# Performance work log

Hardware: AMD Instinct MI355X
Metric: run time of the kernel (lower is better)

Reference implementation:

```python
"""Hybrid bidirectional encoder trunk: DEPTH layers of a macaron block whose token mixing
runs three mixers in parallel head groups (Hymba-style) on one normalised input.

Per layer:
  x <- x + 1/2 * SwiGLU(RMSNorm(x))
  h  = RMSNorm(x);  u = h @ W_in   (single combined projection, columns partitioned)
     group A (256 ch): Conformer conv module   GLU -> depthwise conv(31, centred) -> LayerNorm -> swish -> pointwise
     group B (256 ch): multi-scale pooling      4 x 64 ch, centred mean over 2/4/8/16 positions minus token, per-group linear, per-channel scale
     group C (512 ch): 2-D neighbourhood attn   8 heads x 64, QK-RMSNorm, min(8,ROWS) x 16 clamped window on a 64-wide grid, 2-D relative bias
  x <- x + W_out @ concat(A, B, C)
  x <- x + 1/2 * SwiGLU(RMSNorm(x))

Inputs: x (BATCH, SEQ, D_MODEL) float32 plus per-layer parameters stacked on a leading DEPTH axis.
Output: (BATCH, SEQ, D_MODEL).
"""
import jax, jax.numpy as jnp
from jax import lax
import numpy as np

D_MODEL = 1024
BATCH = 8
SEQ = 4096
DEPTH = 2

D_MIX = D_MODEL
CONV_W = D_MIX // 4
POOL_W = D_MIX // 4
ATTN_W = D_MIX - CONV_W - POOL_W
HEAD_DIM = 64
N_HEADS = ATTN_W // HEAD_DIM
CONV_K = 31
POOL_WINDOWS = (2, 4, 8, 16)
N_POOL_GROUPS = len(POOL_WINDOWS)
POOL_GROUP = POOL_W // N_POOL_GROUPS
GRID_W = 64
WIN_R_MAX = 8
WIN_C = 16
Q_COLS = WIN_C
K_COLS = 2 * WIN_C
D_FF = ((8 * D_MODEL // 3 + 127) // 128) * 128
IN_W = 2 * CONV_W + POOL_W + 3 * ATTN_W
EPS = 1e-6
NEG = -1e30


def rmsnorm(x, g):
    x32 = x.astype(jnp.float32)
    y = x32 * lax.rsqrt(jnp.mean(x32 * x32, axis=-1, keepdims=True) + EPS)
    return (y * g.astype(jnp.float32)).astype(x.dtype)


def layernorm(x, g, b):
    x32 = x.astype(jnp.float32)
    mu = jnp.mean(x32, axis=-1, keepdims=True)
    var = jnp.mean(jnp.square(x32 - mu), axis=-1, keepdims=True)
    y = (x32 - mu) * lax.rsqrt(var + EPS)
    return (y * g.astype(jnp.float32) + b.astype(jnp.float32)).astype(x.dtype)


def swiglu(h, w_gate, w_up, w_down):
    return (jax.nn.silu(h @ w_gate) * (h @ w_up)) @ w_down


def conv_module(a, gate, dw, dw_b, ln_g, ln_b, pw):
    u = a * jax.nn.sigmoid(gate)
    u = lax.conv_general_dilated(
        u, dw[:, None, :], window_strides=(1,),
        padding=[(CONV_K // 2, CONV_K // 2)],
        dimension_numbers=('NWC', 'WIO', 'NWC'),
        feature_group_count=u.shape[-1]) + dw_b
    u = jax.nn.silu(layernorm(u, ln_g, ln_b))
    return u @ pw


def pool_mixer(p, w_group, scale):
    b, s, _ = p.shape
    pg = p.reshape(b, s, N_POOL_GROUPS, POOL_GROUP)
    csum = jnp.concatenate(
        [jnp.zeros((b, 1, N_POOL_GROUPS, POOL_GROUP), jnp.float32),
         jnp.cumsum(pg.astype(jnp.float32), axis=1)], axis=1)
    t = jnp.arange(s)
    means = []
    for gi, w in enumerate(POOL_WINDOWS):
        lo = jnp.clip(t - w // 2, 0, s)
        hi = jnp.clip(t - w // 2 + w, 0, s)
        win_sum = csum[:, hi, gi] - csum[:, lo, gi]
        means.append(win_sum / (hi - lo).astype(jnp.float32)[:, None])
    pooled = jnp.stack(means, axis=2)
    mixed = (pooled - pg.astype(jnp.float32)).astype(p.dtype)
    y = jnp.einsum('bsgc,gcd->bsgd', mixed, w_group).reshape(b, s, POOL_W)
    return y * scale


def _column_blocks():
    n_cb = GRID_W // Q_COLS
    qcol = np.arange(GRID_W).reshape(n_cb, Q_COLS)
    kstart = np.clip(np.arange(n_cb) * Q_COLS - WIN_C // 2, 0, GRID_W - K_COLS)
    kcol = kstart[:, None] + np.arange(K_COLS)
    c0 = np.clip(qcol - WIN_C // 2, 0, GRID_W - WIN_C)
    valid = (kcol[:, None, :] >= c0[:, :, None]) & (kcol[:, None, :] < c0[:, :, None] + WIN_C)
    dc_idx = np.clip(kcol[:, None, :] - qcol[:, :, None] + WIN_C - 1, 0, 2 * WIN_C - 2)
    return kcol, valid, dc_idx


def neighbourhood_attention(q, k, v, rpb):
    b, s, h, d = q.shape
    rows = s // GRID_W
    kr = min(WIN_R_MAX, rows)
    kcol, valid, dc_idx = _column_blocks()
    n_cb = kcol.shape[0]
    qg = q.reshape(b, rows, n_cb, Q_COLS, h, d).transpose(1, 0, 4, 2, 3, 5)
    kg = k.reshape(b, rows, GRID_W, h, d).transpose(0, 3, 1, 2, 4)
    vg = v.reshape(b, rows, GRID_W, h, d).transpose(0, 3, 1, 2, 4)
    scale = HEAD_DIM ** -0.5
    mask = jnp.asarray(valid)[:, :, None, :]

    def one_row(args):
        q_r, r = args
        r0 = jnp.clip(r - kr // 2, 0, rows - kr)
        k_blk = lax.dynamic_slice_in_dim(kg, r0, kr, axis=2)[:, :, :, kcol]
        v_blk = lax.dynamic_slice_in_dim(vg, r0, kr, axis=2)[:, :, :, kcol]
        sc = jnp.einsum('bhnqd,bhinjd->bhnqij', q_r.astype(jnp.float32),
                        k_blk.astype(jnp.float32)) * scale
        dr_idx = r0 + jnp.arange(kr) - r + WIN_R_MAX - 1
        bias = jnp.take(rpb, dr_idx, axis=1)[:, :, dc_idx]
        bias = bias.transpose(0, 2, 3, 1, 4).astype(jnp.float32)
        sc = jnp.where(mask, sc + bias, NEG)
        p = jax.nn.softmax(sc.reshape(b, h, n_cb, Q_COLS, kr * K_COLS), axis=-1).reshape(sc.shape)
        return jnp.einsum('bhnqij,bhinjd->bhnqd', p.astype(v_blk.dtype), v_blk)

    out = lax.map(one_row, (qg, jnp.arange(rows)))
    return out.transpose(1, 0, 3, 4, 2, 5).reshape(b, s, h * d)


def setup_inputs(seed: int = 0) -> dict:
    key = jax.random.key(seed)
    ks = jax.random.split(key, 24)
    f32 = jnp.float32

    def nrm(k, shape, scale):
        return jax.random.normal(k, shape, f32) * scale

    def gain(k, shape):
        return 1.0 + 0.05 * jax.random.normal(k, shape, f32)

    L = DEPTH
    return {
        'x': jax.random.normal(ks[0], (BATCH, SEQ, D_MODEL), f32),
        'ffn1_norm': gain(ks[1], (L, D_MODEL)),
        'ffn1_gate': nrm(ks[2], (L, D_MODEL, D_FF), D_MODEL ** -0.5),
        'ffn1_up': nrm(ks[3], (L, D_MODEL, D_FF), D_MODEL ** -0.5),
        'ffn1_down': nrm(ks[4], (L, D_FF, D_MODEL), D_FF ** -0.5),
        'mix_norm': gain(ks[5], (L, D_MODEL)),
        'w_in': nrm(ks[6], (L, D_MODEL, IN_W), D_MODEL ** -0.5),
        'conv_dw': nrm(ks[7], (L, CONV_K, CONV_W), CONV_K ** -0.5),
        'conv_dw_b': nrm(ks[8], (L, CONV_W), 0.02),
        'conv_ln_g': gain(ks[9], (L, CONV_W)),
        'conv_ln_b': nrm(ks[10], (L, CONV_W), 0.02),
        'conv_pw': nrm(ks[11], (L, CONV_W, CONV_W), CONV_W ** -0.5),
        'pool_w': nrm(ks[12], (L, N_POOL_GROUPS, POOL_GROUP, POOL_GROUP), POOL_GROUP ** -0.5),
        'pool_scale': gain(ks[13], (L, POOL_W)),
        'q_norm': gain(ks[14], (L, HEAD_DIM)),
        'k_norm': gain(ks[15], (L, HEAD_DIM)),
        'rpb': nrm(ks[16], (L, N_HEADS, 2 * WIN_R_MAX - 1, 2 * WIN_C - 1), 0.1),
        'w_out': nrm(ks[17], (L, D_MIX, D_MODEL), D_MIX ** -0.5),
        'ffn2_norm': gain(ks[18], (L, D_MODEL)),
        'ffn2_gate': nrm(ks[19], (L, D_MODEL, D_FF), D_MODEL ** -0.5),
        'ffn2_up': nrm(ks[20], (L, D_MODEL, D_FF), D_MODEL ** -0.5),
        'ffn2_down': nrm(ks[21], (L, D_FF, D_MODEL), D_FF ** -0.5),
    }


def reference(x, ffn1_norm, ffn1_gate, ffn1_up, ffn1_down, mix_norm, w_in,
              conv_dw, conv_dw_b, conv_ln_g, conv_ln_b, conv_pw, pool_w, pool_scale,
              q_norm, k_norm, rpb, w_out, ffn2_norm, ffn2_gate, ffn2_up, ffn2_down):
    b, s, _ = x.shape
    splits = np.cumsum([CONV_W, CONV_W, POOL_W, ATTN_W, ATTN_W])
    for l in range(DEPTH):
        x = x + 0.5 * swiglu(rmsnorm(x, ffn1_norm[l]), ffn1_gate[l], ffn1_up[l], ffn1_down[l])
        h = rmsnorm(x, mix_norm[l])
        u = h @ w_in[l]
        c_a, c_g, p_in, q, k, v = jnp.split(u, splits, axis=-1)
        c_out = conv_module(c_a, c_g, conv_dw[l], conv_dw_b[l], conv_ln_g[l], conv_ln_b[l], conv_pw[l])
        p_out = pool_mixer(p_in, pool_w[l], pool_scale[l])
        q = rmsnorm(q.reshape(b, s, N_HEADS, HEAD_DIM), q_norm[l])
        k = rmsnorm(k.reshape(b, s, N_HEADS, HEAD_DIM), k_norm[l])
        v = v.reshape(b, s, N_HEADS, HEAD_DIM)
        a_out = neighbourhood_attention(q, k, v, rpb[l])
        x = x + jnp.concatenate([c_out, p_out, a_out], axis=-1) @ w_out[l]
        x = x + 0.5 * swiglu(rmsnorm(x, ffn2_norm[l]), ffn2_gate[l], ffn2_up[l], ffn2_down[l])
    return x
```

## Files before the change

### kernel.hip

```cpp
#include <hip/hip_runtime.h>
#include <hip/hip_cooperative_groups.h>
#include <cstdio>
#include <cstdint>
namespace cg = cooperative_groups;
namespace pg8 {
#define PG8_LAS __attribute__((address_space(3)))
typedef unsigned short bf16_t;
typedef short bf16x8 __attribute__((ext_vector_type(8)));
typedef float f32x4 __attribute__((ext_vector_type(4)));
typedef unsigned u32x4 __attribute__((ext_vector_type(4)));
constexpr int BM = 256, BK = 64, HALF = 128, HTB = HALF * BK * 2  , STAGE_BYTES = 8 * HTB, NXCD = 8, WGM = 8;

__host__ __device__ __forceinline__ int lds_byte(int r, int c) { const int st = (r >> 4) * 2 + (c >> 5), rr = r & 15, cc = c & 31, ob = rr * 64 + cc * 2; return st * 1024 + (ob ^ (((ob >> 9) & 1) << 5)); }
__host__ __device__ __forceinline__ void stage_rc(int b, int& R, int& C) { const int st = b / 1024, sb = b % 1024, swz = sb ^ (((sb >> 9) & 1) << 5); R = (st >> 1) * 16 + swz / 64; C = (st & 1) * 32 + (swz % 64) / 2; }
__host__ __device__ __forceinline__ int perm32(int rho) { const int n = rho >> 4, i = rho & 15; return 8 * (i >> 2) + 4 * n + (i & 3); }

struct Unit { int pm, pn; };
struct Gemm { const bf16_t* A; const bf16_t* Bt; int M, N, K; };

struct StaticOrder {
    int nM, nN, nwg, G, c;
    __host__ __device__ void init(int M, int N, int G_, int c_) { nM = M / BM; nN = N / BM; nwg = nM * nN; G = G_; c = c_; }
    __host__ __device__ bool next(int i, Unit& u) const {
        const long L = (long)i * G + c; if (L >= nwg) return false;
        int wgid = (int)L; { const int q = nwg / NXCD, r = nwg % NXCD, xcd = wgid % NXCD, off = wgid / NXCD; wgid = (xcd < r ? xcd * (q + 1) : r * (q + 1) + (xcd - r) * q) + off; }
        const int nig = WGM * nN, gid = wgid / nig, fm = gid * WGM, gsz = (nM - fm) < WGM ? (nM - fm) : WGM;
        u.pm = fm + ((wgid % nig) % gsz); u.pn = (wgid % nig) / gsz; return true;
    }
    __device__ __forceinline__ void a_ready(const Unit&) const {}
    __device__ __forceinline__ void done(const Unit&) const {}
};

__device__ __forceinline__ unsigned cvt_pk_bf16(float lo, float hi) { unsigned r; asm volatile("v_cvt_pk_bf16_f32 %0, %1, %2" : "=v"(r) : "v"(lo), "v"(hi)); return r; }
typedef float f32x2 __attribute__((ext_vector_type(2)));
constexpr float NORM_EPS = 1e-6f;
__device__ __forceinline__ float fsigmoid(float x) { return __builtin_amdgcn_rcpf(1.0f + __expf(-x)); }
__device__ __forceinline__ float row_rstd(const float* ss, int row) { return rsqrtf(ss[row] * (1.0f / 1024.0f) + NORM_EPS); }

struct EpiSwiglu {
    static constexpr bool PERM = true, AFTER_DRAIN = false;
    bf16_t* H; int ldh; const float* ss;
    __device__ __forceinline__ void operator()(const f32x4 (&acc)[2][2][4][2], const Unit& u, int wr, int wc, int fr, int fq) const {
        const int row0 = u.pm * BM + wr * 64 + fr, col0 = u.pn * HALF + wc * 32 + 8 * fq;
#pragma unroll
        for (int ai = 0; ai < 2; ++ai)
#pragma unroll
            for (int m = 0; m < 4; ++m) { const int row = row0 + ai * HALF + m * 16; const float rs = row_rstd(ss, row);
                float h[8];
#pragma unroll
                for (int n = 0; n < 2; ++n)
#pragma unroll
                    for (int e = 0; e < 4; ++e) { const float g = acc[ai][0][m][n][e] * rs, up = acc[ai][1][m][n][e] * rs; h[4 * n + e] = g * fsigmoid(g) * up; }
                u32x4 w; w.x = cvt_pk_bf16(h[0], h[1]); w.y = cvt_pk_bf16(h[2], h[3]); w.z = cvt_pk_bf16(h[4], h[5]); w.w = cvt_pk_bf16(h[6], h[7]);
                *(u32x4*)(H + (size_t)row * ldh + col0) = w; }
    }
};
struct EpiResid {
    static constexpr bool PERM = true, AFTER_DRAIN = false;
    const float* base; float* out; bf16_t* xb; float* ssn; float alpha;
    __device__ __forceinline__ void operator()(const f32x4 (&acc)[2][2][4][2], const Unit& u, int wr, int wc, int fr, int fq) const {
        const int row0 = u.pm * BM + wr * 64 + fr, col0 = u.pn * BM + wc * 32 + 8 * fq;
#pragma unroll
        for (int ai = 0; ai < 2; ++ai)
#pragma unroll
            for (int m = 0; m < 4; ++m) { const int row = row0 + ai * HALF + m * 16; float part = 0.f;
#pragma unroll
                for (int bj = 0; bj < 2; ++bj) { const size_t off = (size_t)row * 1024 + col0 + bj * HALF;
                    const f32x4 b0 = *(const f32x4*)(base + off), b1 = *(const f32x4*)(base + off + 4);
                    const f32x4 o0 = b0 + acc[ai][bj][m][0] * alpha, o1 = b1 + acc[ai][bj][m][1] * alpha;
                    *(f32x4*)(out + off) = o0; *(f32x4*)(out + off + 4) = o1;
                    if (ssn) { u32x4 w; w.x = cvt_pk_bf16(o0[0], o0[1]); w.y = cvt_pk_bf16(o0[2], o0[3]); w.z = cvt_pk_bf16(o1[0], o1[1]); w.w = cvt_pk_bf16(o1[2], o1[3]);
                        *(u32x4*)(xb + off) = w;
                        part += (o0[0] * o0[0] + o0[1] * o0[1]) + (o0[2] * o0[2] + o0[3] * o0[3]) + (o1[0] * o1[0] + o1[1] * o1[1]) + (o1[2] * o1[2] + o1[3] * o1[3]); } }
                if (ssn) { part += __shfl_xor(part, 16); part += __shfl_xor(part, 32); if (fq == 0) unsafeAtomicAdd(ssn + row, part); } }
    }
};
struct EpiWin {
    static constexpr bool PERM = true, AFTER_DRAIN = false;
    bf16_t *CU, *P, *Q, *Kq; const float* ss; const float *qg, *kg;
    __device__ __forceinline__ void operator()(const f32x4 (&acc)[2][2][4][2], const Unit& u, int wr, int wc, int fr, int fq) const {
        const int row0 = u.pm * BM + wr * 64 + fr, pn = u.pn;
        if (pn < 2) {
#pragma unroll
            for (int ai = 0; ai < 2; ++ai)
#pragma unroll
                for (int m = 0; m < 4; ++m) { const int row = row0 + ai * HALF + m * 16; const float rs = row_rstd(ss, row); float h[8];
#pragma unroll
                    for (int n = 0; n < 2; ++n)
#pragma unroll
                        for (int e = 0; e < 4; ++e) { const float a = acc[ai][0][m][n][e] * rs, g = acc[ai][1][m][n][e] * rs; h[4 * n + e] = a * fsigmoid(g); }
                    u32x4 w; w.x = cvt_pk_bf16(h[0], h[1]); w.y = cvt_pk_bf16(h[2], h[3]); w.z = cvt_pk_bf16(h[4], h[5]); w.w = cvt_pk_bf16(h[6], h[7]);
                    *(u32x4*)(CU + (size_t)row * 256 + pn * HALF + wc * 32 + 8 * fq) = w; }
        } else if (pn == 2) {
#pragma unroll
            for (int ai = 0; ai < 2; ++ai)
#pragma unroll
                for (int m = 0; m < 4; ++m) { const int row = row0 + ai * HALF + m * 16; const float rs = row_rstd(ss, row);
#pragma unroll
                    for (int bj = 0; bj < 2; ++bj) { const f32x4 v0 = acc[ai][bj][m][0] * rs, v1 = acc[ai][bj][m][1] * rs;
                        u32x4 w; w.x = cvt_pk_bf16(v0[0], v0[1]); w.y = cvt_pk_bf16(v0[2], v0[3]); w.z = cvt_pk_bf16(v1[0], v1[1]); w.w = cvt_pk_bf16(v1[2], v1[3]);
                        *(u32x4*)(P + (size_t)row * 256 + bj * HALF + wc * 32 + 8 * fq) = w; } }
        } else {
            const int which = (pn - 3) >> 1, head = 4 * ((pn - 3) & 1) + wc;
            const float* gp = (which ? kg : qg) + 8 * fq; const float post = which ? 1.0f : 0.125f;
            f32x4 gv[2][2];
#pragma unroll
            for (int bj = 0; bj < 2; ++bj)
#pragma unroll
                for (int n = 0; n < 2; ++n) gv[bj][n] = *(const f32x4*)(gp + 32 * bj + 4 * n) * post;
            bf16_t* dst = (which ? Kq : Q) + head * 64 + 8 * fq;
#pragma unroll
            for (int ai = 0; ai < 2; ++ai)
#pragma unroll
                for (int m = 0; m < 4; ++m) { const int row = row0 + ai * HALF + m * 16; const float rs = row_rstd(ss, row);
                    f32x4 v[2][2]; float q = 0.f;
#pragma unroll
                    for (int bj = 0; bj < 2; ++bj)
#pragma unroll
                        for (int n = 0; n < 2; ++n) { v[bj][n] = acc[ai][bj][m][n] * rs; const f32x4 x = v[bj][n]; q += (x[0] * x[0] + x[1] * x[1]) + (x[2] * x[2] + x[3] * x[3]); }
                    q += __shfl_xor(q, 16); q += __shfl_xor(q, 32);
                    const float r2 = rsqrtf(q * (1.0f / 64.0f) + NORM_EPS);
#pragma unroll
                    for (int bj = 0; bj < 2; ++bj) { const f32x4 v0 = v[bj][0] * gv[bj][0] * r2, v1 = v[bj][1] * gv[bj][1] * r2;
                        u32x4 w; w.x = cvt_pk_bf16(v0[0], v0[1]); w.y = cvt_pk_bf16(v0[2], v0[3]); w.z = cvt_pk_bf16(v1[0], v1[1]); w.w = cvt_pk_bf16(v1[2], v1[3]);
                        *(u32x4*)(dst + (size_t)row * 512 + 32 * bj) = w; } }
        }
    }
};
struct EpiVT {
    static constexpr bool PERM = true, AFTER_DRAIN = false;
    bf16_t* VT; const float* ss; int ldv;
    __device__ __forceinline__ void operator()(const f32x4 (&acc)[2][2][4][2], const Unit& u, int wr, int wc, int fr, int fq) const {
        const int row0 = u.pm * BM + wr * 64 + fr, col0 = u.pn * BM + wc * 32 + 8 * fq;
        f32x4 rsv[2][2];
#pragma unroll
        for (int bj = 0; bj < 2; ++bj)
#pragma unroll
            for (int n = 0; n < 2; ++n) { const f32x4 s4 = *(const f32x4*)(ss + col0 + bj * HALF + 4 * n);
                rsv[bj][n] = (f32x4){rsqrtf(s4[0] * (1.0f / 1024.0f) + NORM_EPS), rsqrtf(s4[1] * (1.0f / 1024.0f) + NORM_EPS), rsqrtf(s4[2] * (1.0f / 1024.0f) + NORM_EPS), rsqrtf(s4[3] * (1.0f / 1024.0f) + NORM_EPS)}; }
#pragma unroll
        for (int ai = 0; ai < 2; ++ai)
#pragma unroll
            for (int m = 0; m < 4; ++m) { bf16_t* rowp = VT + (size_t)(row0 + ai * HALF + m * 16) * ldv + col0;
#pragma unroll
                for (int bj = 0; bj < 2; ++bj) { const f32x4 v0 = acc[ai][bj][m][0] * rsv[bj][0], v1 = acc[ai][bj][m][1] * rsv[bj][1];
                    u32x4 w; w.x = cvt_pk_bf16(v0[0], v0[1]); w.y = cvt_pk_bf16(v0[2], v0[3]); w.z = cvt_pk_bf16(v1[0], v1[1]); w.w = cvt_pk_bf16(v1[2], v1[3]);
                    *(u32x4*)(rowp + bj * HALF) = w; } }
    }
};
template <class Epi, class Sched, bool ALIGN_EPI = false, bool SP2 = false>
__device__ __forceinline__ void gemm_phase(PG8_LAS unsigned char* lds, const Gemm g, const Sched& S, const Epi& E) {
    int tid_ = threadIdx.x; asm volatile("" : "+v"(tid_));
    const int tid = tid_, wid = __builtin_amdgcn_readfirstlane(tid >> 6), lane = tid & 63, wr = wid >> 2, wc = wid & 3, fr = lane & 15, fq = lane >> 4;
    const int K = g.K, nt = K / BK;
    unsigned voffA[2], voffB[2];
#pragma unroll
    for (int i = 0; i < 2; ++i) { int R, C; stage_rc(tid * 16 + i * 8192, R, C); const int Rb = Epi::PERM ? ((R & ~31) + perm32(R & 31)) : R;
        voffA[i] = (unsigned)(R * K + C) * 2u; voffB[i] = (unsigned)(Rb * K + C) * 2u; }
    const size_t kstep = (size_t)(BK * 2);
    const size_t hstep = (size_t)HALF * K * 2;
    const size_t tstep = 2 * hstep;
    const unsigned ldsw = (unsigned)wid * 1024u;
    const int aoff = lds_byte(wr * 64 + fr, fq * 8), boff = lds_byte(wc * 32 + fr, fq * 8);
#define PG8_SA(b, h) (((b) * 2 + (h)) * HTB)
#define PG8_SB(b, h) ((4 + (b) * 2 + (h)) * HTB)
#define PG8_STAGE(bufoff, gbase, voff) do { _Pragma("unroll") for (int _i = 0; _i < 2; ++_i) \
        __builtin_amdgcn_global_load_lds((const unsigned*)((const char*)(gbase) + (voff)[_i]), (PG8_LAS unsigned*)(lds + (bufoff) + ldsw + _i * 8192), 16, 0, 0); } while (0)
#define PG8_LDA(dst, b, h) do { _Pragma("unroll") for (int m = 0; m < 4; ++m) _Pragma("unroll") for (int k = 0; k < 2; ++k) dst[m][k] = *(const PG8_LAS bf16x8*)(lds + PG8_SA(b, h) + aoff + m * 2048 + k * 1024); } while (0)
#define PG8_LDB(dst, b, h) do { _Pragma("unroll") for (int n = 0; n < 2; ++n) _Pragma("unroll") for (int k = 0; k < 2; ++k) dst[n][k] = *(const PG8_LAS bf16x8*)(lds + PG8_SB(b, h) + boff + n * 2048 + k * 1024); } while (0)
#define PG8_MMA(ai, bj, At, Bt) do { __builtin_amdgcn_s_setprio(1); _Pragma("unroll") for (int m = 0; m < 4; ++m) _Pragma("unroll") for (int n = 0; n < 2; ++n) _Pragma("unroll") for (int k = 0; k < 2; ++k) \
        acc[ai][bj][m][n] = __builtin_amdgcn_mfma_f32_16x16x32_bf16(Bt[n][k], At[m][k], acc[ai][bj][m][n], 0, 0, 0); __builtin_amdgcn_s_setprio(0); } while (0)
#define PG8_WAIT_V(n) asm volatile("s_waitcnt vmcnt(" #n ")" ::: "memory")
#define PG8_WAIT_L(n) asm volatile("s_waitcnt lgkmcnt(" #n ")" ::: "memory")
#define PG8_BAR __builtin_amdgcn_s_barrier()
#define PG8_SCHED __builtin_amdgcn_sched_barrier(0)
    Unit cur, nxt; int ui = 0;
    if (!S.next(0, cur)) return;
    f32x4 acc[2][2][4][2];
#pragma unroll
    for (int a = 0; a < 2; ++a)
#pragma unroll
        for (int b = 0; b < 2; ++b)
#pragma unroll
            for (int m = 0; m < 4; ++m)
#pragma unroll
                for (int n = 0; n < 2; ++n) acc[a][b][m][n] = (f32x4){0.f, 0.f, 0.f, 0.f};
    bf16x8 At[4][2], B0[2][2], B1[2][2];
    const char* cA = (const char*)g.A + (size_t)cur.pm * tstep; const char* cB = (const char*)g.Bt + (size_t)cur.pn * tstep;
    S.a_ready(cur);
    if constexpr (SP2) {
        PG8_STAGE(PG8_SB(0, 0), cB, voffB); PG8_STAGE(PG8_SB(0, 1), cB + hstep, voffB); PG8_STAGE(PG8_SA(0, 0), cA, voffA); PG8_STAGE(PG8_SA(0, 1), cA + hstep, voffA);
        if (wr == 1) PG8_BAR;
        PG8_WAIT_V(2); PG8_BAR;
        PG8_STAGE(PG8_SB(1, 0), cB + kstep, voffB); PG8_STAGE(PG8_SA(1, 0), cA + kstep, voffA); PG8_STAGE(PG8_SB(1, 1), cB + hstep + kstep, voffB);
        PG8_WAIT_V(6); PG8_BAR;
    } else {
        PG8_STAGE(PG8_SB(0, 0), cB, voffB); PG8_STAGE(PG8_SA(0, 0), cA, voffA); PG8_STAGE(PG8_SB(0, 1), cB + hstep, voffB); PG8_STAGE(PG8_SA(0, 1), cA + hstep, voffA);
        if (wr == 1) PG8_BAR;
        PG8_WAIT_V(4); PG8_BAR;
        PG8_STAGE(PG8_SB(1, 0), cB + kstep, voffB); PG8_STAGE(PG8_SA(1, 0), cA + kstep, voffA); PG8_STAGE(PG8_SB(1, 1), cB + hstep + kstep, voffB);
// ... 32 lines not shown
            PG8_BAR; PG8_WAIT_L(0); PG8_MMA(0, 1, At, B1); PG8_BAR;
            PG8_LDA(At, 1, 1); PG8_STAGE(PG8_SA(1, 0), a3, voffA);
            PG8_BAR; PG8_WAIT_L(0); PG8_MMA(1, 0, At, B0); PG8_BAR; PG8_SCHED;
            PG8_STAGE(PG8_SB(1, 1), b3 + hstep, voffB);
            PG8_WAIT_V(6); PG8_BAR; PG8_MMA(1, 1, At, B1); PG8_BAR;
            }
        }
        if constexpr (ALIGN_EPI) { if (wr == 0) PG8_BAR; }
        if constexpr (!Epi::AFTER_DRAIN) { E(acc, cur, wr, wc, fr, fq); S.done(cur); }
        if (!has_next) break;
#pragma unroll
        for (int a = 0; a < 2; ++a)
#pragma unroll
            for (int b = 0; b < 2; ++b)
#pragma unroll
                for (int m = 0; m < 4; ++m)
#pragma unroll
                    for (int n = 0; n < 2; ++n) acc[a][b][m][n] = (f32x4){0.f, 0.f, 0.f, 0.f};
        cur = nxt; cA = nA; cB = nB; ++ui;
        if constexpr (ALIGN_EPI) { if (wr == 1) PG8_BAR; }
    }
    PG8_WAIT_V(0);
    if constexpr (!ALIGN_EPI) { if (wr == 0) PG8_BAR; }
    PG8_BAR;
    if constexpr (Epi::AFTER_DRAIN) { E.fused(acc, cur, wr, wc, fr, fq, lds, wid, lane); S.done(cur); }
#undef PG8_SA
#undef PG8_SB
#undef PG8_STAGE
#undef PG8_LDA
#undef PG8_LDB
#undef PG8_MMA
#undef PG8_WAIT_V
#undef PG8_WAIT_L
#undef PG8_BAR
#undef PG8_SCHED
}
}

constexpr int DM = 1024, NB = 8, SEQ = 4096, MTOK = NB * SEQ, DFF = 2816, INW = 2304, NLAYER = 2, NHEAD = 8;
constexpr int NGU = 2 * DFF;
constexpr int NWIN = 1792;
constexpr float EPS = 1e-6f;
constexpr size_t MiB = 1u << 20;
constexpr size_t WS_CTL = 0, CTL_ZERO_BYTES = 65536; constexpr int CW_BAR = 4096;
constexpr size_t WS_SS = 1 * MiB;
constexpr size_t WS_W = 2 * MiB, W_LAYER = 40 * MiB;
constexpr size_t WO_GU1 = 0, WO_D1 = 11 * MiB, WO_WIN = WO_D1 + 5632 * 1024, WO_WV = WO_WIN + 3584 * 1024, WO_WO = WO_WV + 1 * MiB, WO_GU2 = WO_WO + 2 * MiB, WO_D2 = WO_GU2 + 11 * MiB;
static_assert(WO_D2 + 5632 * 1024 <= W_LAYER, "weights per layer");
constexpr size_t WS_XB = 82 * MiB;
constexpr size_t WS_H = 146 * MiB;
constexpr size_t WS_CU = WS_H, WS_P = WS_CU + 16 * MiB, WS_Q = WS_P + 16 * MiB, WS_K = WS_Q + 32 * MiB, WS_VT = WS_K + 32 * MiB;
constexpr size_t WS_Z = 322 * MiB, WS_END = 386 * MiB;
static_assert(WS_VT + 32 * MiB <= WS_Z && WS_W + 2 * W_LAYER <= WS_XB, "d_ws map");
constexpr int LDS_BYTES = 131072 + 16384;
constexpr int RPB_OFF = 131072, MISC_OFF = 131072 + 15360;

#define LAS __attribute__((address_space(3)))
typedef unsigned short bf16;
typedef unsigned v4u __attribute__((ext_vector_type(4)));
typedef unsigned v2u __attribute__((ext_vector_type(2)));
typedef float f32x4 __attribute__((ext_vector_type(4)));
typedef short bf16x8 __attribute__((ext_vector_type(8)));
#define LDS_WAIT() asm volatile("s_waitcnt lgkmcnt(0)" ::: "memory")
__device__ __forceinline__ float bf2f(unsigned short v) { return __uint_as_float((unsigned)v << 16); }
__device__ __forceinline__ unsigned pk2(float lo, float hi) { return pg8::cvt_pk_bf16(lo, hi); }
__device__ __forceinline__ float wave_sum(float v) {
#pragma unroll
    for (int o = 1; o < 64; o <<= 1) v += __shfl_xor(v, o);
    return v;
}

typedef __attribute__((address_space(1))) unsigned gu32;
#define RLX_AGENT __ATOMIC_RELAXED, __HIP_MEMORY_SCOPE_AGENT
#define XB_TMO      128
#define XB_XCNT(j)  (256  + 64 * (j))
#define XB_XSUB(j)  (1280 + 64 * (j))
#define XB_XGEN(j)  (2304 + 64 * (j))
#define XB_TOP      3328
#define XB_TOPGEN   3392
#define XCD_BAR_WORDS 3456
#define XB_SPIN_CAP (1u << 18)

__device__ __forceinline__ unsigned xb_ld(unsigned* p)              { return __hip_atomic_load(p, __ATOMIC_RELAXED, __HIP_MEMORY_SCOPE_AGENT); }
__device__ __forceinline__ unsigned xb_add(unsigned* p, unsigned v) { return __hip_atomic_fetch_add(p, v, __ATOMIC_RELAXED, __HIP_MEMORY_SCOPE_AGENT); }
__device__ __forceinline__ unsigned xb_xcc_id() { return (unsigned)__builtin_amdgcn_s_getreg((3 << 11) | 20) & 0xFu; }
#define XB_SPIN(cond, bar) do { unsigned _sp = 0; while (cond) { __builtin_amdgcn_s_sleep(1); \
    if ((++_sp & 255u) == 0u) { if (xb_ld(&(bar)[XB_TMO])) break; if (_sp > XB_SPIN_CAP) { atomicAdd(&(bar)[XB_TMO], 1u); break; } } } } while (0)

struct XcdBarrier {
    unsigned* bar; unsigned x;
    volatile LAS unsigned* st;
};

__device__ __forceinline__ XcdBarrier xcd_barrier_post(unsigned* bar, volatile LAS unsigned* st) {
    XcdBarrier b; b.bar = bar; b.x = xb_xcc_id(); b.st = st;
    if (threadIdx.x == 0) (void)xb_add(&bar[XB_XCNT(b.x)], 1u);
    return b;
}
__device__ __forceinline__ void xcd_barrier_complete(unsigned* bar, unsigned x, unsigned& nloc, unsigned& nx) {
    const unsigned G = gridDim.x * gridDim.y * gridDim.z;
    unsigned sum, cnt, mine, sp = 0u;
    for (;;) {
        sum = 0u; cnt = 0u; mine = 0u;
#pragma unroll
        for (unsigned j = 0; j < 16; ++j) { const unsigned c = xb_ld(&bar[XB_XCNT(j)]); sum += c; cnt += (c > 0u) ? 1u : 0u; mine = (j == x) ? c : mine; }
        if (sum == G) break;
        __builtin_amdgcn_s_sleep(1);
        if ((++sp & 255u) == 0u) { if (xb_ld(&bar[XB_TMO])) break; if (sp > XB_SPIN_CAP) { atomicAdd(&bar[XB_TMO], 1u); break; } }
// ... 77 lines not shown
            const int f = r / I_GU; r %= I_GU; const int kb = r / 176, nb = r % 176, cc = 32 * nb, pn = cc >> 8, bj = (cc >> 7) & 1, j = cc & 127;
            const float* Wg = a.in[f ? 19 : 2] + (size_t)l * DM * DFF; const float* Wu = a.in[f ? 20 : 3] + (size_t)l * DM * DFF; const float* g = a.in[f ? 18 : 1] + l * DM;
            tr_item(bj ? Wu : Wg, DFF, 128 * pn + j, g, (bf16*)(wl + (f ? WO_GU2 : WO_GU1)), DM, cc, 64 * kb, 0, scr, lane); continue; }
        r -= 2 * I_GU;
        if (r < 2 * I_D) { const int f = r / I_D; r %= I_D; const int kb = r / 32, nb = r % 32;
            tr_item(a.in[f ? 21 : 4] + (size_t)l * DFF * DM, DM, 32 * nb, nullptr, (bf16*)(wl + (f ? WO_D2 : WO_D1)), DFF, 32 * nb, 64 * kb, 0, scr, lane); continue; }
        r -= 2 * I_D;
        if (r < I_WIN) { const int kb = r / 56, nb = r % 56, cc = 32 * nb; int src;
            if (cc < 512) { const int pn = cc >> 8, bj = (cc >> 7) & 1, j = cc & 127; src = (bj ? 256 : 0) + 128 * pn + j; }
            else if (cc < 768) src = cc;
            else { const int t = cc - 768, which = t >> 9, t2 = t & 511, pn2 = t2 >> 8, bj = (t2 >> 7) & 1, wc = (t2 >> 5) & 3; src = 768 + which * 512 + 256 * pn2 + 64 * wc + 32 * bj; }
            tr_item(a.in[6] + (size_t)l * DM * INW, INW, src, a.in[5] + l * DM, (bf16*)(wl + WO_WIN), DM, cc, 64 * kb, 0, scr, lane); continue; }
        r -= I_WIN;
        if (r < I_WV) { const int kb = r / 16, nb = r % 16;
            tr_item(a.in[6] + (size_t)l * DM * INW, INW, 1792 + 32 * nb, a.in[5] + l * DM, (bf16*)(wl + WO_WV), DM, 32 * nb, 64 * kb, 0, scr, lane); continue; }
        r -= I_WV;
        const float* wout = a.in[17] + (size_t)l * DM * DM;
        if (r < I_WO) { const int kb = r / 32, nb = r % 32;
            tr_item(wout + (size_t)512 * DM, DM, 32 * nb, nullptr, (bf16*)(wl + WO_WO), DM, 32 * nb, 64 * kb, 512, scr, lane); continue; }
        r -= I_WO;
        { const int kg = r / 16, nb = r % 16, k0 = 8 * kg;
            if (k0 < 256) fold_item(a.in[11] + (size_t)l * 65536, 256, k0, nullptr, wout, 256, (bf16*)(wl + WO_WO), k0, 64 * nb, lane);
            else { const int gi = (k0 - 256) >> 6, c0 = (k0 - 256) & 63;
                fold_item(a.in[12] + (size_t)l * 16384 + gi * 4096, 64, c0, a.in[13] + l * 256 + 64 * gi, wout + (size_t)(256 + 64 * gi) * DM, 64, (bf16*)(wl + WO_WO), k0, 64 * nb, lane); } }
    }
    const float* x = a.in[0]; bf16* XB = (bf16*)(ws + WS_XB); float* SS = (float*)(ws + WS_SS);
    for (int m0 = gw * 4; m0 < MTOK; m0 += NGW * 4) {
        f32x4 v[4][4];
#pragma unroll
        for (int q = 0; q < 4; ++q) { const f32x4* xr = (const f32x4*)(x + (size_t)(m0 + q) * DM) + lane;
#pragma unroll
            for (int j = 0; j < 4; ++j) v[q][j] = xr[64 * j]; }
        __builtin_amdgcn_sched_barrier(0);
#pragma unroll
        for (int q = 0; q < 4; ++q) { float s = 0.f;
#pragma unroll
            for (int j = 0; j < 4; ++j) s += (v[q][j].x * v[q][j].x + v[q][j].y * v[q][j].y) + (v[q][j].z * v[q][j].z + v[q][j].w * v[q][j].w);
            s = wave_sum(s);
            v2u* o8 = (v2u*)(XB + (size_t)(m0 + q) * DM) + lane;
#pragma unroll
            for (int j = 0; j < 4; ++j) { v2u w; w.x = pk2(v[q][j].x, v[q][j].y); w.y = pk2(v[q][j].z, v[q][j].w); o8[64 * j] = w; }
            if (lane == 0) SS[m0 + q] = s; }
    }
    for (int i = gw * 64 + lane; i < 5 * MTOK; i += NGW * 64) SS[MTOK + i] = 0.f;
}

#define SCHED_FENCE() __builtin_amdgcn_sched_barrier(0)
__device__ __forceinline__ void attn_unit(int b, int h, int r, int cb, const bf16* Q, const bf16* K, const bf16* VT, const LAS float* rpbs, bf16* Z, int lane) {
    const int fr = lane & 15, fq = lane >> 4;
    const int r0 = min(max(r - 4, 0), 56), kstart = min(max(16 * cb - 8, 0), 32), qcol = 16 * cb + fr, c0 = min(max(qcol - 8, 0), 48);
    const size_t tokb = (size_t)b * SEQ;
    const bf16* qp = Q + (tokb + r * 64 + qcol) * 512 + h * 64 + 8 * fq;
    const bf16x8 q0 = *(const bf16x8*)qp, q1 = *(const bf16x8*)(qp + 32);
    const char* kb = (const char*)(K + (tokb + r0 * 64 + kstart) * 512 + h * 64);
    const unsigned koff = (unsigned)((8 * (fr >> 2) + (fr & 3)) * 512 + 8 * fq) * 2u;
    bf16x8 kf[8][2][2];
#pragma unroll
    for (int i = 0; i < 8; ++i)
#pragma unroll
        for (int t = 0; t < 2; ++t)
#pragma unroll
            for (int ks = 0; ks < 2; ++ks) kf[i][t][ks] = *(const bf16x8*)(kb + (size_t)i * 65536 + (koff + t * 4096u + ks * 64u));
    SCHED_FENCE();
    f32x4 s[8][2];
#pragma unroll
    for (int i = 0; i < 8; ++i)
#pragma unroll
        for (int t = 0; t < 2; ++t) { f32x4 c = (f32x4){0.f, 0.f, 0.f, 0.f};
            c = __builtin_amdgcn_mfma_f32_16x16x32_bf16(kf[i][t][0], q0, c, 0, 0, 0); c = __builtin_amdgcn_mfma_f32_16x16x32_bf16(kf[i][t][1], q1, c, 0, 0, 0); s[i][t] = c; }
    SCHED_FENCE();
    const char* vb = (const char*)(VT + (size_t)(h * 64) * MTOK + tokb + r0 * 64 + kstart);
    const unsigned voff = (unsigned)(16 * (fr >> 2) + (fr & 3)) * (unsigned)(MTOK * 2) + 16u * fq;
    bf16x8 vf[8][4];
#pragma unroll
    for (int i = 0; i < 8; ++i)
#pragma unroll
        for (int jd = 0; jd < 4; ++jd) vf[i][jd] = *(const bf16x8*)(vb + (size_t)jd * (4 * MTOK * 2) + (voff + i * 128u));
    SCHED_FENCE();
    int dcc[8]; bool val[8];
#pragma unroll
    for (int j = 0; j < 8; ++j) { const int kc = kstart + 8 * fq + j, dc = kc - qcol + 15; val[j] = (kc >= c0) && (kc < c0 + 16); dcc[j] = min(max(dc, 0), 30); }
    float mx = -3.0e38f;
#pragma unroll
    for (int i = 0; i < 8; ++i) { const LAS float* bp = rpbs + h * 465 + (r0 + i - r + 7) * 31;
#pragma unroll
        for (int t = 0; t < 2; ++t)
#pragma unroll
            for (int e = 0; e < 4; ++e) { const int j = 4 * t + e; const float v = val[j] ? s[i][t][e] + bp[dcc[j]] : -1.0e30f; s[i][t][e] = v; mx = fmaxf(mx, v); } }
    mx = fmaxf(mx, __shfl_xor(mx, 16)); mx = fmaxf(mx, __shfl_xor(mx, 32));
    float l = 0.f; bf16x8 pb[8];
#pragma unroll
    for (int i = 0; i < 8; ++i) { float p[8];
#pragma unroll
        for (int t = 0; t < 2; ++t)
#pragma unroll
            for (int e = 0; e < 4; ++e) { const float pv = __expf(s[i][t][e] - mx); p[4 * t + e] = pv; l += pv; }
        v4u w; w.x = pk2(p[0], p[1]); w.y = pk2(p[2], p[3]); w.z = pk2(p[4], p[5]); w.w = pk2(p[6], p[7]);
        pb[i] = __builtin_bit_cast(bf16x8, w); }
    l += __shfl_xor(l, 16); l += __shfl_xor(l, 32);
    SCHED_FENCE();
    f32x4 o[4];
#pragma unroll
    for (int jd = 0; jd < 4; ++jd) o[jd] = (f32x4){0.f, 0.f, 0.f, 0.f};
#pragma unroll
    for (int i = 0; i < 8; ++i)
#pragma unroll
        for (int jd = 0; jd < 4; ++jd) o[jd] = __builtin_amdgcn_mfma_f32_16x16x32_bf16(vf[i][jd], pb[i], o[jd], 0, 0, 0);
    const float il = 1.0f / l;
    bf16* zp = Z + (tokb + r * 64 + qcol) * 1024 + 512 + h * 64 + 16 * fq;
    v4u w0, w1;
    w0.x = pk2(o[0][0] * il, o[0][1] * il); w0.y = pk2(o[0][2] * il, o[0][3] * il); w0.z = pk2(o[1][0] * il, o[1][1] * il); w0.w = pk2(o[1][2] * il, o[1][3] * il);
    w1.x = pk2(o[2][0] * il, o[2][1] * il); w1.y = pk2(o[2][2] * il, o[2][3] * il); w1.z = pk2(o[3][0] * il, o[3][1] * il); w1.w = pk2(o[3][2] * il, o[3][3] * il);
    *(v4u*)zp = w0; *(v4u*)(zp + 8) = w1;
    SCHED_FENCE();
}
__device__ __forceinline__ void conv_load(const bf16* cp, int tb, unsigned short (&raw)[38]) {
#pragma unroll
    for (int j = 0; j < 38; ++j) raw[j] = cp[(ptrdiff_t)(tb - 15) * 256 + j * 256];
}
__device__ __forceinline__ void conv_item(int item, const bf16* CU, const float* dw, const float* dwb, const float* lng, const float* lnb, bf16* Z, LAS float* st, int tid) {
    const int b = item >> 6, t0 = (item & 63) * 64, c = tid & 255, half = tid >> 8, lane = tid & 63, wave = tid >> 6;
    const bf16* cp = CU + (size_t)b * SEQ * 256 + c;
    unsigned short raw[38], rawn[38];
    conv_load(cp, t0 + half * 32, raw);
    float w[31];
#pragma unroll
    for (int k = 0; k < 31; ++k) w[k] = dw[k * 256 + c];
    const float bias = dwb[c];
#pragma unroll
    for (int ch = 0; ch < 4; ++ch) { const int tb = t0 + half * 32 + ch * 8;
        if (ch < 3) conv_load(cp, tb + 8, rawn);
        SCHED_FENCE();
        float in[38];
#pragma unroll
        for (int j = 0; j < 38; ++j) { const int tt = tb - 15 + j; in[j] = (tt >= 0 && tt < SEQ) ? bf2f(raw[j]) : 0.f; }
#pragma unroll
        for (int o = 0; o < 8; ++o) { float acc = bias;
#pragma unroll
            for (int k = 0; k < 31; ++k) acc += w[k] * in[o + k];
            st[(half * 32 + ch * 8 + o) * 256 + c] = acc; }
        SCHED_FENCE();
// ... 45 lines not shown
    cg::grid_group grid = cg::this_grid();
    const int tid = threadIdx.x, lane = tid & 63, wave = __builtin_amdgcn_readfirstlane(tid >> 6);
    const int G = gridDim.x, bid = blockIdx.x;
    const int vcu = (G % 8 == 0) ? (bid % 8) * (G / 8) + bid / 8 : bid;
    unsigned char* ws = a.ws;
    float* SS = (float*)(ws + WS_SS); bf16* XB = (bf16*)(ws + WS_XB); bf16* H = (bf16*)(ws + WS_H); bf16* Z = (bf16*)(ws + WS_Z);
    bf16 *CU = (bf16*)(ws + WS_CU), *P = (bf16*)(ws + WS_P), *Qb = (bf16*)(ws + WS_Q), *Kb = (bf16*)(ws + WS_K), *VT = (bf16*)(ws + WS_VT);

    { volatile LAS unsigned* misc = (volatile LAS unsigned*)(lds + MISC_OFF); if (tid < 16) misc[tid] = 0u; }
    __syncthreads();
    XcdBarrier bar = xcd_barrier_post((unsigned*)(ws + WS_CTL) + CW_BAR, (volatile LAS unsigned*)(lds + MISC_OFF));
#ifndef REP_PRO
#define REP_PRO 1
#endif
#ifndef REP_MIX
#define REP_MIX 1
#endif
#ifndef REP_G1
#define REP_G1 1
#endif
#ifndef REP_G3
#define REP_G3 1
#endif
#ifndef REP_SYNC
#define REP_SYNC 1
#endif
#pragma unroll 1
    for (int rep = 0; rep < REP_PRO; ++rep) { prologue(a, lds, vcu * 8 + wave, G * 8, wave, lane); __syncthreads(); }
    grid.sync();

#pragma unroll 1
    for (int step = 0; step < 2 * NLAYER; ++step) {
        const int l = step >> 1, f = step & 1;
        unsigned char* wl = ws + WS_W + (size_t)l * W_LAYER;
        if (f == 1) {
            const float* ssm = SS + (size_t)(3 * l + 1) * MTOK;
#pragma unroll 1
            for (int rep = 0; rep < REP_G3; ++rep) {
            { pg8::Gemm g{XB, (const bf16*)(wl + WO_WIN), MTOK, NWIN, DM}; pg8::StaticOrder S; S.init(MTOK, NWIN, G, bid);
              pg8::EpiWin E{CU, P, Qb, Kb, ssm, a.in[14] + l * 64, a.in[15] + l * 64};
              pg8::gemm_phase<pg8::EpiWin, pg8::StaticOrder, true, true>(lds, g, S, E); }
            { pg8::Gemm g{(const bf16*)(wl + WO_WV), XB, 512, MTOK, DM}; pg8::StaticOrder S; S.init(512, MTOK, G, bid);
              pg8::EpiVT E{VT, ssm, MTOK};
              pg8::gemm_phase<pg8::EpiVT, pg8::StaticOrder, true, true>(lds, g, S, E); }
            }
#pragma unroll 1
            for (int rep = 0; rep < REP_SYNC; ++rep) xcd_barrier(bar);
#pragma unroll 1
            for (int rep = 0; rep < REP_MIX; ++rep) {
                int mt_ = threadIdx.x; asm volatile("" : "+v"(mt_));
                const int tid = mt_, lane = tid & 63, wave = __builtin_amdgcn_readfirstlane(tid >> 6);
                LAS float* rpbs = (LAS float*)(lds + RPB_OFF);
                const float* rpb = a.in[16] + (size_t)l * 3720;
                for (int i = tid; i < 3720; i += 512) rpbs[i] = rpb[i];
                __syncthreads();
                const int a0 = (int)((long)vcu * 2048 / G), a1 = (int)((long)(vcu + 1) * 2048 / G);
                for (int it = a0; it < a1; ++it) { const int bh = it >> 5, rp = it & 31;
                    attn_unit(bh >> 3, bh & 7, 2 * rp + (wave >> 2), wave & 3, Qb, Kb, VT, rpbs, Z, lane); }
                __syncthreads();
                const int c0i = (int)((long)vcu * 512 / G), c1i = (int)((long)(vcu + 1) * 512 / G);
                for (int it = c0i; it < c1i; ++it)
                    conv_item(it, CU, a.in[7] + (size_t)l * 31 * 256, a.in[8] + l * 256, a.in[9] + l * 256, a.in[10] + l * 256, Z, (LAS float*)lds, tid);
                for (int it = c0i; it < c1i; ++it) pool_item(it, P, Z, tid);
                __syncthreads();
            }
            xcd_barrier(bar);
            { pg8::Gemm g{Z, (const bf16*)(wl + WO_WO), MTOK, DM, DM}; pg8::StaticOrder S; S.init(MTOK, DM, G, bid);
              pg8::EpiResid E{a.out, a.out, XB, SS + (size_t)(3 * l + 2) * MTOK, 1.0f};
              pg8::gemm_phase<pg8::EpiResid, pg8::StaticOrder, true, true>(lds, g, S, E); }
            xcd_barrier(bar);
        }
#pragma unroll 1
        for (int rep = 0; rep < REP_G1; ++rep)
        { pg8::Gemm g{XB, (const bf16*)(wl + (f ? WO_GU2 : WO_GU1)), MTOK, NGU, DM}; pg8::StaticOrder S; S.init(MTOK, NGU, G, bid);
          pg8::EpiSwiglu E{H, DFF, SS + (size_t)(3 * l + (f ? 2 : 0)) * MTOK};
          pg8::gemm_phase<pg8::EpiSwiglu, pg8::StaticOrder, true, true>(lds, g, S, E); }
        xcd_barrier(bar);
        { pg8::Gemm g{H, (const bf16*)(wl + (f ? WO_D2 : WO_D1)), MTOK, DM, DFF}; pg8::StaticOrder S; S.init(MTOK, DM, G, bid);
          const bool last = (step == 2 * NLAYER - 1);
          pg8::EpiResid E{step == 0 ? a.in[0] : a.out, a.out, XB, last ? nullptr : SS + (size_t)(f ? 3 * (l + 1) : 3 * l + 1) * MTOK, 0.5f};
          pg8::gemm_phase<pg8::EpiResid, pg8::StaticOrder, true, true>(lds, g, S, E); }
        if (step != 2 * NLAYER - 1) xcd_barrier(bar);
    }
}

extern "C" void kernel_launch(void* const* d_in, const int* in_sizes, int n_in, void* d_out, int out_size, void* d_ws, size_t ws_size, hipStream_t stream) {
    static int grid = 0;
    if (grid == 0) {
        if (n_in != 22 || in_sizes[0] != MTOK * DM || out_size != MTOK * DM || ws_size < WS_END) { fprintf(stderr, "kernel_launch: unexpected shapes (n_in %d, in0 %d, out %d, ws %zu); nothing launched\n", n_in, n_in > 0 ? in_sizes[0] : -1, out_size, ws_size); grid = -1; return; }
        int dev = 0, cus = 0, per_cu = 0;
        if (hipGetDevice(&dev) != hipSuccess || hipDeviceGetAttribute(&cus, hipDeviceAttributeMultiprocessorCount, dev) != hipSuccess) { grid = -1; return; }
        if (hipFuncSetAttribute((const void*)fwd_megakernel, hipFuncAttributeMaxDynamicSharedMemorySize, LDS_BYTES) != hipSuccess) { fprintf(stderr, "kernel_launch: hipFuncSetAttribute failed\n"); grid = -1; return; }
        if (hipOccupancyMaxActiveBlocksPerMultiprocessor(&per_cu, (const void*)fwd_megakernel, 512, LDS_BYTES) != hipSuccess || per_cu < 1) { fprintf(stderr, "kernel_launch: occupancy query gave %d\n", per_cu); (void)hipGetLastError(); per_cu = 1; }
        grid = cus * 1;
    }
    if (grid < 0) return;
    if (hipMemsetAsync((char*)d_ws + WS_CTL, 0, CTL_ZERO_BYTES, stream) != hipSuccess) { fprintf(stderr, "kernel_launch: hipMemsetAsync failed\n"); return; }
    Args a{};
    for (int i = 0; i < 22; ++i) a.in[i] = (const float*)d_in[i];
    a.out = (float*)d_out; a.ws = (unsigned char*)d_ws;
    void* args[] = {&a};
    hipError_t e = hipLaunchCooperativeKernel((const void*)fwd_megakernel, dim3(grid), dim3(512), args, LDS_BYTES, stream);
    if (e != hipSuccess) fprintf(stderr, "kernel_launch: cooperative launch failed: %s (grid %d)\n", hipGetErrorString(e), grid);
}
```

Before: 3.164 ms.

## Store K and V in attention-tile-blocked layout and pad relative bias table

The K and V^T epilogues now write in a blocked per-(batch, head, grid-row) layout that matches the MFMA fragment order the neighbourhood-attention unit reads, so K and V fragment loads become contiguous instead of strided across tokens. The relative position bias is expanded in LDS into a zero-padded 64-wide table, which replaces per-element clamped index math and validity selects with straight loads plus an additive mask. Repetition macros for profiling are added but default to 1. The cost is extra address arithmetic in the epilogues and a larger LDS footprint.

```diff
diff --git a/kernel.hip b/kernel.hip
--- a/kernel.hip
+++ b/kernel.hip
@@ -42,6 +42,13 @@
     bf16_t* H; int ldh; const float* ss;
     __device__ __forceinline__ void operator()(const f32x4 (&acc)[2][2][4][2], const Unit& u, int wr, int wc, int fr, int fq) const {
         const int row0 = u.pm * BM + wr * 64 + fr, col0 = u.pn * HALF + wc * 32 + 8 * fq;
+#ifndef REP_EPI
+#define REP_EPI 1
+#endif
+#if REP_EPI > 1
+#pragma unroll 1
+        for (int rep = 0; rep < REP_EPI; ++rep)
+#endif
 #pragma unroll
         for (int ai = 0; ai < 2; ++ai)
 #pragma unroll
@@ -108,7 +115,7 @@
             for (int bj = 0; bj < 2; ++bj)
 #pragma unroll
                 for (int n = 0; n < 2; ++n) gv[bj][n] = *(const f32x4*)(gp + 32 * bj + 4 * n) * post;
-            bf16_t* dst = (which ? Kq : Q) + head * 64 + 8 * fq;
+            bf16_t* dst = Q + head * 64 + 8 * fq;
 #pragma unroll
             for (int ai = 0; ai < 2; ++ai)
 #pragma unroll
@@ -123,7 +130,9 @@
 #pragma unroll
                     for (int bj = 0; bj < 2; ++bj) { const f32x4 v0 = v[bj][0] * gv[bj][0] * r2, v1 = v[bj][1] * gv[bj][1] * r2;
                         u32x4 w; w.x = cvt_pk_bf16(v0[0], v0[1]); w.y = cvt_pk_bf16(v0[2], v0[3]); w.z = cvt_pk_bf16(v1[0], v1[1]); w.w = cvt_pk_bf16(v1[2], v1[3]);
-                        *(u32x4*)(dst + (size_t)row * 512 + 32 * bj) = w; } }
+                        if (which) { const int tb_ = row >> 12, ts_ = row & 4095, gr = ts_ >> 6, col = ts_ & 63;
+                            *(u32x4*)(Kq + ((size_t)((tb_ * 8 + head) * 64 + gr) * 4096 + ((((col >> 2) & 1) * 2 + bj) * 8 + (col >> 3)) * 128 + (col & 3) * 32 + fq * 8)) = w; }
+                        else *(u32x4*)(dst + (size_t)row * 512 + 32 * bj) = w; } }
         }
     }
 };
@@ -141,11 +150,12 @@
 #pragma unroll
         for (int ai = 0; ai < 2; ++ai)
 #pragma unroll
-            for (int m = 0; m < 4; ++m) { bf16_t* rowp = VT + (size_t)(row0 + ai * HALF + m * 16) * ldv + col0;
+            for (int m = 0; m < 4; ++m) { const int dim = row0 + ai * HALF + m * 16, hh = dim >> 6, d = dim & 63, jd = (d >> 2) & 3, frv = 4 * (d >> 4) + (d & 3);
 #pragma unroll
                 for (int bj = 0; bj < 2; ++bj) { const f32x4 v0 = acc[ai][bj][m][0] * rsv[bj][0], v1 = acc[ai][bj][m][1] * rsv[bj][1];
                     u32x4 w; w.x = cvt_pk_bf16(v0[0], v0[1]); w.y = cvt_pk_bf16(v0[2], v0[3]); w.z = cvt_pk_bf16(v1[0], v1[1]); w.w = cvt_pk_bf16(v1[2], v1[3]);
-                    *(u32x4*)(rowp + bj * HALF) = w; } }
+                    const int tok = col0 + bj * HALF, tb_ = tok >> 12, ts_ = tok & 4095, gr = ts_ >> 6, col = ts_ & 63;
+                    *(u32x4*)(VT + ((size_t)((tb_ * 8 + hh) * 64 + gr) * 4096 + (jd * 8 + (col >> 3)) * 128 + frv * 8)) = w; } }
     }
 };
 template <class Epi, class Sched, bool ALIGN_EPI = false, bool SP2 = false>
@@ -284,8 +294,8 @@
 constexpr size_t WS_CU = WS_H, WS_P = WS_CU + 16 * MiB, WS_Q = WS_P + 16 * MiB, WS_K = WS_Q + 32 * MiB, WS_VT = WS_K + 32 * MiB;
 constexpr size_t WS_Z = 322 * MiB, WS_END = 386 * MiB;
 static_assert(WS_VT + 32 * MiB <= WS_Z && WS_W + 2 * W_LAYER <= WS_XB, "d_ws map");
-constexpr int LDS_BYTES = 131072 + 16384;
-constexpr int RPB_OFF = 131072, MISC_OFF = 131072 + 15360;
+constexpr int LDS_BYTES = 131072 + 30720 + 64;
+constexpr int RPB_OFF = 131072, MISC_OFF = 131072 + 30720;
 
 #define LAS __attribute__((address_space(3)))
 typedef unsigned short bf16;
@@ -469,15 +479,16 @@
     const size_t tokb = (size_t)b * SEQ;
     const bf16* qp = Q + (tokb + r * 64 + qcol) * 512 + h * 64 + 8 * fq;
     const bf16x8 q0 = *(const bf16x8*)qp, q1 = *(const bf16x8*)(qp + 32);
-    const char* kb = (const char*)(K + (tokb + r0 * 64 + kstart) * 512 + h * 64);
-    const unsigned koff = (unsigned)((8 * (fr >> 2) + (fr & 3)) * 512 + 8 * fq) * 2u;
+    const int g0 = kstart >> 3;
+    const char* kb = (const char*)(K + ((size_t)((b * 8 + h) * 64 + r0) * 4096 + g0 * 128));
+    const unsigned koff = (unsigned)(fr * 64 + fq * 16);
     bf16x8 kf[8][2][2];
 #pragma unroll
     for (int i = 0; i < 8; ++i)
 #pragma unroll
         for (int t = 0; t < 2; ++t)
 #pragma unroll
-            for (int ks = 0; ks < 2; ++ks) kf[i][t][ks] = *(const bf16x8*)(kb + (size_t)i * 65536 + (koff + t * 4096u + ks * 64u));
+            for (int ks = 0; ks < 2; ++ks) kf[i][t][ks] = *(const bf16x8*)(kb + (size_t)(i * 8192 + (t * 2 + ks) * 2048) + koff);
     SCHED_FENCE();
     f32x4 s[8][2];
 #pragma unroll
@@ -486,24 +497,27 @@
         for (int t = 0; t < 2; ++t) { f32x4 c = (f32x4){0.f, 0.f, 0.f, 0.f};
             c = __builtin_amdgcn_mfma_f32_16x16x32_bf16(kf[i][t][0], q0, c, 0, 0, 0); c = __builtin_amdgcn_mfma_f32_16x16x32_bf16(kf[i][t][1], q1, c, 0, 0, 0); s[i][t] = c; }
     SCHED_FENCE();
-    const char* vb = (const char*)(VT + (size_t)(h * 64) * MTOK + tokb + r0 * 64 + kstart);
-    const unsigned voff = (unsigned)(16 * (fr >> 2) + (fr & 3)) * (unsigned)(MTOK * 2) + 16u * fq;
+    const char* vb = (const char*)(VT + ((size_t)((b * 8 + h) * 64 + r0) * 4096 + g0 * 128));
+    const unsigned voff = (unsigned)(fq * 256 + fr * 16);
     bf16x8 vf[8][4];
 #pragma unroll
     for (int i = 0; i < 8; ++i)
 #pragma unroll
-        for (int jd = 0; jd < 4; ++jd) vf[i][jd] = *(const bf16x8*)(vb + (size_t)jd * (4 * MTOK * 2) + (voff + i * 128u));
+        for (int jd = 0; jd < 4; ++jd) vf[i][jd] = *(const bf16x8*)(vb + (size_t)(i * 8192 + jd * 2048) + voff);
     SCHED_FENCE();
-    int dcc[8]; bool val[8];
-#pragma unroll
-    for (int j = 0; j < 8; ++j) { const int kc = kstart + 8 * fq + j, dc = kc - qcol + 15; val[j] = (kc >= c0) && (kc < c0 + 16); dcc[j] = min(max(dc, 0), 30); }
+    float negm[8];
+#pragma unroll
+    for (int j = 0; j < 8; ++j) { const int kc = kstart + 8 * fq + j; negm[j] = ((kc >= c0) && (kc < c0 + 16)) ? 0.f : -1.0e30f; }
     float mx = -3.0e38f;
-#pragma unroll
-    for (int i = 0; i < 8; ++i) { const LAS float* bp = rpbs + h * 465 + (r0 + i - r + 7) * 31;
+    const LAS float* bp0 = rpbs + (h * 15 + (r0 - r + 7)) * 64 + (kstart + 8 * fq - qcol + 15 + 16);
+#pragma unroll
+    for (int i = 0; i < 8; ++i) { float bv[8];
+#pragma unroll
+        for (int j = 0; j < 8; ++j) bv[j] = bp0[i * 64 + j];
 #pragma unroll
         for (int t = 0; t < 2; ++t)
 #pragma unroll
-            for (int e = 0; e < 4; ++e) { const int j = 4 * t + e; const float v = val[j] ? s[i][t][e] + bp[dcc[j]] : -1.0e30f; s[i][t][e] = v; mx = fmaxf(mx, v); } }
+            for (int e = 0; e < 4; ++e) { const int j = 4 * t + e; const float v = (s[i][t][e] + bv[j]) + negm[j]; s[i][t][e] = v; mx = fmaxf(mx, v); } }
     mx = fmaxf(mx, __shfl_xor(mx, 16)); mx = fmaxf(mx, __shfl_xor(mx, 32));
     float l = 0.f; bf16x8 pb[8];
 #pragma unroll
@@ -655,16 +669,27 @@
                 const int tid = mt_, lane = tid & 63, wave = __builtin_amdgcn_readfirstlane(tid >> 6);
                 LAS float* rpbs = (LAS float*)(lds + RPB_OFF);
                 const float* rpb = a.in[16] + (size_t)l * 3720;
-                for (int i = tid; i < 3720; i += 512) rpbs[i] = rpb[i];
+                for (int i = tid; i < 8 * 15 * 64; i += 512) { const int dc = (i & 63) - 16; rpbs[i] = (dc >= 0 && dc < 31) ? rpb[(i >> 6) * 31 + dc] : 0.f; }
                 __syncthreads();
                 const int a0 = (int)((long)vcu * 2048 / G), a1 = (int)((long)(vcu + 1) * 2048 / G);
+#ifndef REP_ATT
+#define REP_ATT 1
+#endif
+#ifndef REP_CP
+#define REP_CP 1
+#endif
+#pragma unroll 1
+                for (int rep2 = 0; rep2 < REP_ATT; ++rep2)
                 for (int it = a0; it < a1; ++it) { const int bh = it >> 5, rp = it & 31;
                     attn_unit(bh >> 3, bh & 7, 2 * rp + (wave >> 2), wave & 3, Qb, Kb, VT, rpbs, Z, lane); }
                 __syncthreads();
                 const int c0i = (int)((long)vcu * 512 / G), c1i = (int)((long)(vcu + 1) * 512 / G);
+#pragma unroll 1
+                for (int rep2 = 0; rep2 < REP_CP; ++rep2) {
                 for (int it = c0i; it < c1i; ++it)
                     conv_item(it, CU, a.in[7] + (size_t)l * 31 * 256, a.in[8] + l * 256, a.in[9] + l * 256, a.in[10] + l * 256, Z, (LAS float*)lds, tid);
                 for (int it = c0i; it < c1i; ++it) pool_item(it, P, Z, tid);
+                }
                 __syncthreads();
             }
             xcd_barrier(bar);
```

After: 3.029 ms. 4.2% less time.
